# Performance work log

Hardware: AMD Instinct MI355X
Metric: run time of the kernel (lower is better)

Reference implementation:

```python
import jax
import jax.numpy as jnp
from jax import lax

D_MODEL = 1024
BATCH = 16
SEQ = 256
DEPTH = 4
DEC_BATCH = 4
DEC_SEQ = 1024
PAST_LEN = 256

GRID_W = 64
N_MIXERS = 3
N_MLA_LAYERS = (DEPTH + 2) // 3
N_GMLP_LAYERS = (DEPTH + 1) // 3
N_SWA_LAYERS = DEPTH // 3
ALPHA = (2.0 * DEPTH) ** 0.25
BETA = (8.0 * DEPTH) ** -0.25
MLA_HEADS = 8
MLA_Q_LORA = 384
MLA_KV_LORA = 256
MLA_NOPE = 128
MLA_ROPE = 64
MLA_V = 128
GM_FF = 6 * D_MODEL
GM_HALF = GM_FF // 2
GM_GROUPS = 8
CHUNK = 128
SWA_HEADS = 16
SWA_KV_HEADS = 4
SWA_HEAD_DIM = 64
WINDOW = 128
BAND = 128
N_EXPERTS = 16
EXPERT_FF = 2 * D_MODEL
EC_CAPACITY = 2
Q_BLOCK = 128
ROPE_BASE = 10000.0
NEG_INF = -1e30
EPS = 1e-6
F32 = jnp.float32


def rms_norm(x, gain):
    x32 = x.astype(F32)
    y = x32 * lax.rsqrt(jnp.mean(x32 * x32, axis=-1, keepdims=True) + EPS)
    return y.astype(x.dtype) * gain


def layer_norm(x, gain, bias=None):
    x32 = x.astype(F32)
    mu = jnp.mean(x32, axis=-1, keepdims=True)
    var = jnp.mean(jnp.square(x32 - mu), axis=-1, keepdims=True)
    y = ((x32 - mu) * lax.rsqrt(var + EPS)).astype(x.dtype) * gain
    return y if bias is None else y + bias


def modulation(cond, w, b):
    m = jax.nn.silu(cond) @ w + b
    return jnp.split(m[:, None, :], 6, axis=-1)


def axial_rope(x):
    L, d = x.shape[1], x.shape[-1]
    rows = L // GRID_W
    t_row = jnp.repeat(jnp.arange(rows), GRID_W).astype(F32)
    t_col = jnp.tile(jnp.arange(GRID_W), rows).astype(F32)
    n_freq = d // 4
    inv_freq = ROPE_BASE ** (-jnp.arange(n_freq, dtype=F32) / n_freq)

    def rot(xa, t):
        ang = t[:, None] * inv_freq[None, :]
        cos = jnp.cos(ang)[None, :, None, :]
        sin = jnp.sin(ang)[None, :, None, :]
        x1, x2 = jnp.split(xa, 2, axis=-1)
        return jnp.concatenate([x1 * cos - x2 * sin, x2 * cos + x1 * sin], axis=-1)

    xr, xc = jnp.split(x.astype(F32), 2, axis=-1)
    return jnp.concatenate([rot(xr, t_row), rot(xc, t_col)], axis=-1).astype(x.dtype)


def dense_attn(q, k, v, scale, sink=None):
    B, Lq, Hk, G, dk = q.shape
    nq = Lq // Q_BLOCK
    qb = jnp.moveaxis(q.reshape(B, nq, Q_BLOCK, Hk, G, dk), 1, 0)

    def one_block(qi):
        s = jnp.einsum('bqhgd,bkhd->bhgqk', qi, k).astype(F32) * scale
        if sink is not None:
            sk = jnp.broadcast_to(sink.astype(F32)[None, :, :, None, None], s.shape[:-1] + (1,))
            p = jax.nn.softmax(jnp.concatenate([s, sk], axis=-1), axis=-1)[..., :-1]
        else:
            p = jax.nn.softmax(s, axis=-1)
        return jnp.einsum('bhgqk,bkhd->bqhgd', p.astype(v.dtype), v)

    o = lax.map(one_block, qb)
    return jnp.moveaxis(o, 0, 1).reshape(B, Lq, Hk * G * v.shape[-1])


def window_attn(q, k, v, k_ctx, v_ctx, sink, scale):
    B, L, Hk, G, d = q.shape
    Lc = k_ctx.shape[1]
    nb = L // BAND
    qb = q.reshape(B, nb, BAND, Hk, G, d)

    def band(t):
        tp = jnp.pad(t, ((0, 0), (BAND, BAND), (0, 0), (0, 0))).reshape(B, nb + 2, BAND, Hk, t.shape[-1])
        return jnp.concatenate([tp[:, :-2], tp[:, 1:-1], tp[:, 2:]], axis=2)

    kb, vb = band(k), band(v)
    qi = jnp.arange(BAND)[:, None]
    kj = jnp.arange(3 * BAND)[None, :]
    rel = kj - BAND - qi
    kpos = jnp.arange(nb)[:, None, None] * BAND + kj[None] - BAND
    valid = (jnp.abs(rel) <= WINDOW)[None] & (kpos >= 0) & (kpos < L)

    s_loc = jnp.einsum('bnqhgd,bnkhd->bnhgqk', qb, kb).astype(F32) * scale
    s_loc = jnp.where(valid[None, :, None, None], s_loc, NEG_INF)
    s_ctx = jnp.einsum('bnqhgd,bchd->bnhgqc', qb, k_ctx).astype(F32) * scale
    s_sink = jnp.broadcast_to(sink.astype(F32)[None, None, :, :, None, None], s_loc.shape[:-1] + (1,))
    p = jax.nn.softmax(jnp.concatenate([s_loc, s_ctx, s_sink], axis=-1), axis=-1)
    p_loc = p[..., :3 * BAND].astype(v.dtype)
    p_ctx = p[..., 3 * BAND:3 * BAND + Lc].astype(v.dtype)
    o = (jnp.einsum('bnhgqk,bnkhd->bnqhgd', p_loc, vb)
         + jnp.einsum('bnhgqc,bchd->bnqhgd', p_ctx, v_ctx))
    return o.reshape(B, L, Hk * G * d)


def mla_project(h, w_in, q_gain, kv_gain, w_q_up):
    z = h @ w_in
    c_q, c_kv, k_pe = jnp.split(z, [MLA_Q_LORA, MLA_Q_LORA + MLA_KV_LORA], axis=-1)
    q = jnp.einsum('blr,rhd->blhd', rms_norm(c_q, q_gain), w_q_up)
    return q, rms_norm(c_kv, kv_gain), k_pe


def mla_keys_values(c_kv, k_pe, w_kv_up):
    kv = jnp.einsum('blr,rhd->blhd', c_kv, w_kv_up)
    k_nope, v = jnp.split(kv, [MLA_NOPE], axis=-1)
    k_rope = jnp.broadcast_to(k_pe[:, :, None, :], k_nope.shape[:3] + (MLA_ROPE,))
    return jnp.concatenate([k_nope, k_rope], axis=-1), v


def mla_context(h, w_in, q_gain, kv_gain, w_q_up, w_kv_up, w_out):
    q, c_kv, k_pe = mla_project(h, w_in, q_gain, kv_gain, w_q_up)
    k, v = mla_keys_values(c_kv, k_pe, w_kv_up)
    o = dense_attn(q[:, :, :, None, :], k, v, (MLA_NOPE + MLA_ROPE) ** -0.5)
    return o @ w_out, c_kv, k_pe


def mla_latent(h, ckv_ctx, kpe_ctx, w_in, q_gain, kv_gain, w_q_up, w_kv_up, w_out):
    q, c_kv, k_pe = mla_project(h, w_in, q_gain, kv_gain, w_q_up)
    q = jnp.concatenate([q[..., :MLA_NOPE], axial_rope(q[..., MLA_NOPE:])], axis=-1)
    k_pe = axial_rope(k_pe[:, :, None, :])[:, :, 0, :]
    k_lat, v_lat = mla_keys_values(c_kv, k_pe, w_kv_up)
    k_ctx, v_ctx = mla_keys_values(ckv_ctx, kpe_ctx, w_kv_up)
    k = jnp.concatenate([k_ctx, k_lat], axis=1)
    v = jnp.concatenate([v_ctx, v_lat], axis=1)
    o = dense_attn(q[:, :, :, None, :], k, v, (MLA_NOPE + MLA_ROPE) ** -0.5)
    return o @ w_out


def gmlp(h, w_in, v_gain, w_s, b_s, w_out):
    B, L, _ = h.shape
    z = jax.nn.gelu(h @ w_in)
    u, v = jnp.split(z, 2, axis=-1)
    v = layer_norm(v, v_gain)
    nc = L // CHUNK
    v = v.reshape(B, nc, CHUNK, GM_GROUPS, GM_HALF // GM_GROUPS)
    mixed = jnp.einsum('gnm,bkmgc->bkngc', w_s, v) + b_s.T[None, None, :, :, None]
    return (u * mixed.reshape(B, L, GM_HALF)) @ w_out


def swa_project(h, w_qkv):
    B, L, _ = h.shape
    qkv = h @ w_qkv
    q, k, v = jnp.split(qkv, [SWA_HEADS * SWA_HEAD_DIM, (SWA_HEADS + SWA_KV_HEADS) * SWA_HEAD_DIM], axis=-1)
    return (q.reshape(B, L, SWA_HEADS, SWA_HEAD_DIM),
            k.reshape(B, L, SWA_KV_HEADS, SWA_HEAD_DIM),
            v.reshape(B, L, SWA_KV_HEADS, SWA_HEAD_DIM))


def swa_context(h, w_qkv, sink, w_out):
    B, L, _ = h.shape
    q, k, v = swa_project(h, w_qkv)
    G = SWA_HEADS // SWA_KV_HEADS
    o = dense_attn(q.reshape(B, L, SWA_KV_HEADS, G, SWA_HEAD_DIM), k, v,
                   SWA_HEAD_DIM ** -0.5, sink.reshape(SWA_KV_HEADS, G))
    return o @ w_out, k, v


def swa_latent(h, k_ctx, v_ctx, w_qkv, sink, w_out):
    B, L, _ = h.shape
    q, k, v = swa_project(h, w_qkv)
    q, k = axial_rope(q), axial_rope(k)
    G = SWA_HEADS // SWA_KV_HEADS
    o = window_attn(q.reshape(B, L, SWA_KV_HEADS, G, SWA_HEAD_DIM), k, v, k_ctx, v_ctx,
                    sink.reshape(SWA_KV_HEADS, G), SWA_HEAD_DIM ** -0.5)
    return o @ w_out


def ec_moe(h, router, w_gate, w_up, w_down):
    x = h.reshape(-1, h.shape[-1])
    n_tok = x.shape[0]
    cap = EC_CAPACITY * n_tok // N_EXPERTS
    aff = jax.nn.softmax((x @ router).astype(F32), axis=-1)
    gate, idx = lax.top_k(aff.T, cap)
    xe = x[idx]
    hid = jax.nn.silu(jnp.einsum('ecd,edf->ecf', xe, w_gate)) * jnp.einsum('ecd,edf->ecf', xe, w_up)
    ye = jnp.einsum('ecf,efd->ecd', hid, w_down) * gate[..., None].astype(x.dtype)
    out = jnp.zeros_like(x).at[idx.reshape(-1)].add(ye.reshape(-1, x.shape[-1]))
    return out.reshape(h.shape)


def setup_inputs(seed: int = 0) -> dict:
    key = jax.random.key(seed)
    keys = jax.random.split(key, 40)
    counter = iter(range(40))

    def nrm(shape, scale=1.0):
        return jax.random.normal(keys[next(counter)], shape, F32) * scale

    d = D_MODEL
    return {
        'x_prompt': nrm((BATCH, SEQ, d)),
        'x_sample': nrm((DEC_BATCH, DEC_SEQ, d)),
        'cache_mla_ckv': nrm((DEC_BATCH, N_MLA_LAYERS, PAST_LEN, MLA_KV_LORA)),
        'cache_mla_kpe': nrm((DEC_BATCH, N_MLA_LAYERS, PAST_LEN, MLA_ROPE)),
        'cache_swa_k': nrm((DEC_BATCH, N_SWA_LAYERS, PAST_LEN, SWA_KV_HEADS, SWA_HEAD_DIM)),
        'cache_swa_v': nrm((DEC_BATCH, N_SWA_LAYERS, PAST_LEN, SWA_KV_HEADS, SWA_HEAD_DIM)),
        'c': nrm((DEC_BATCH, d)),
        'c_ctx': nrm((d,)),
        'mod_w': nrm((DEPTH, d, 6 * d), 0.5 * d ** -0.5),
        'mod_b': nrm((DEPTH, 6 * d), 0.02),
        'ln_gain': 1.0 + nrm((DEPTH, 2, d), 0.02),
        'ln_bias': nrm((DEPTH, 2, d), 0.02),
        'mla_w_in': nrm((N_MLA_LAYERS, d, MLA_Q_LORA + MLA_KV_LORA + MLA_ROPE), d ** -0.5),
        'mla_q_gain': 1.0 + nrm((N_MLA_LAYERS, MLA_Q_LORA), 0.02),
        'mla_kv_gain': 1.0 + nrm((N_MLA_LAYERS, MLA_KV_LORA), 0.02),
        'mla_w_q_up': nrm((N_MLA_LAYERS, MLA_Q_LORA, MLA_HEADS, MLA_NOPE + MLA_ROPE), MLA_Q_LORA ** -0.5),
        'mla_w_kv_up': nrm((N_MLA_LAYERS, MLA_KV_LORA, MLA_HEADS, MLA_NOPE + MLA_V), MLA_KV_LORA ** -0.5),
        'mla_w_out': nrm((N_MLA_LAYERS, MLA_HEADS * MLA_V, d), BETA * (MLA_HEADS * MLA_V) ** -0.5),
        'gm_w_in': nrm((N_GMLP_LAYERS, d, GM_FF), d ** -0.5),
        'gm_v_gain': 1.0 + nrm((N_GMLP_LAYERS, GM_HALF), 0.02),
        'gm_w_s': nrm((N_GMLP_LAYERS, GM_GROUPS, CHUNK, CHUNK), 0.5 * CHUNK ** -0.5),
        'gm_b_s': 1.0 + nrm((N_GMLP_LAYERS, GM_GROUPS, CHUNK), 0.1),
        'gm_w_out': nrm((N_GMLP_LAYERS, GM_HALF, d), BETA * GM_HALF ** -0.5),
        'swa_w_qkv': nrm((N_SWA_LAYERS, d, (SWA_HEADS + 2 * SWA_KV_HEADS) * SWA_HEAD_DIM), d ** -0.5),
        'swa_sink': nrm((N_SWA_LAYERS, SWA_HEADS), 0.5),
# ... rest of the reference not shown
```

## Files before the change

kernel.hip:

```cpp
#include <hip/hip_runtime.h>
#include <stdint.h>
#include <stdio.h>

#ifndef N_LAUNCH_PER_PHASE
#define N_LAUNCH_PER_PHASE 0
#endif

#define DEVI __device__ __forceinline__
#define LAS __attribute__((address_space(3)))
typedef unsigned short bf16_t;
typedef short bf16x8 __attribute__((ext_vector_type(8)));
typedef float f32x4 __attribute__((ext_vector_type(4)));
typedef float f32x2 __attribute__((ext_vector_type(2)));
typedef unsigned u32x4 __attribute__((ext_vector_type(4)));
typedef unsigned u32x2 __attribute__((ext_vector_type(2)));
typedef LAS unsigned char lds_t;

constexpr int D = 1024;
constexpr int NTOK = 8192, NPR = 4096;
constexpr int NROWS_KV = 9216;
constexpr int DEPTH = 4;
constexpr float ALPHA_F = 1.681792830507429f;
constexpr float EPS_F = 1e-6f;
constexpr float LOG2E = 1.4426950408889634f;
// ... 708 lines not shown
        float kp = z[640 + lane];
        if (row < NPR) {
            const int b = row >> 8, t = row & 255;
            *(f32x4*)(p.out + OUT_CKV + ((size_t)(b * 2 + j) * 256 + t) * 256 + lane * 4) = kn;
            p.out[OUT_KPE + ((size_t)(b * 2 + j) * 256 + t) * 64 + lane] = kp;
        } else {
            const int t = (row - NPR) & 1023;
            const int pos = lane < 32 ? (t >> 6) : (t & 63);
            const float cs = rope_tab[(pos * 16 + (lane & 15)) * 2], sn = rope_tab[(pos * 16 + (lane & 15)) * 2 + 1];
            const float other = __shfl_xor(kp, 16);
            kp = (lane & 16) ? (kp * cs + other * sn) : (kp * cs - other * sn);
        }
        p.KPE[(size_t)row * 64 + lane] = (bf16_t)(pk_bf16(kp, 0.f) & 0xffffu);
    }
}

DEVI void phase_ln_a(const Params& p, int layer, lds_t* lds, int bid, int nblk, int tid) {
    const int lane = tid & 63, wave = tid >> 6;
    LAS float* rt = (LAS float*)lds;
    const float* router = p.moe_router + (size_t)layer * 1024 * 16;
    __syncthreads();
    for (int i = tid; i < 4096; i += NTHREADS) {
        const f32x4 w = *(const f32x4*)(router + i * 4);
        const int k = i >> 2, e0 = (i & 3) * 4;
        rt[(e0 + 0) * 1024 + k] = w[0]; rt[(e0 + 1) * 1024 + k] = w[1]; rt[(e0 + 2) * 1024 + k] = w[2]; rt[(e0 + 3) * 1024 + k] = w[3];
    }
    __syncthreads();
    const float* lg = p.ln_gain + (layer * 2 + 0) * 1024; const float* lb = p.ln_bias + (layer * 2 + 0) * 1024;
    for (int r0 = (bid * 8 + wave) * 4; r0 < NTOK; r0 += nblk * 32) {
        const int cnd = cond_of_row(r0);
        const float* sh = modp(p, layer, cnd, 3); const float* scl = modp(p, layer, cnd, 4);
        f32x4 v[4][4];
        float mu[4], rs[4];
        const float* xres = layer ? p.X0 : (r0 < NPR ? p.x_prompt : p.x_sample - (size_t)NPR * D);
        const bf16_t* Y0 = (const bf16_t*)p.T; const bf16_t* Y1 = Y0 + (size_t)NTOK * D;
#pragma unroll
        for (int j = 0; j < 4; ++j)
#pragma unroll
            for (int i = 0; i < 4; ++i) {
                const size_t o = (size_t)(r0 + j) * D + lane * 4 + 256 * i;
                const u32x2 ya = *(const u32x2*)(Y0 + o), yb = *(const u32x2*)(Y1 + o);
                f32x4 yv; yv[0] = bf_lo(ya.x) + bf_lo(yb.x); yv[1] = bf_hi(ya.x) + bf_hi(yb.x); yv[2] = bf_lo(ya.y) + bf_lo(yb.y); yv[3] = bf_hi(ya.y) + bf_hi(yb.y);
                v[j][i] = *(const f32x4*)(xres + o) * ALPHA_F + yv;
            }
#pragma unroll
        for (int j = 0; j < 4; ++j) { float s = 0.f;
#pragma unroll
            for (int i = 0; i < 4; ++i) s += (v[j][i][0] + v[j][i][1]) + (v[j][i][2] + v[j][i][3]);
            mu[j] = s; }
#pragma unroll
        for (int j = 0; j < 4; ++j) mu[j] = wave_sum(mu[j]) * (1.0f / 1024.0f);
#pragma unroll
        for (int j = 0; j < 4; ++j) { float q = 0.f;
#pragma unroll
            for (int i = 0; i < 4; ++i) { v[j][i] = v[j][i] - mu[j]; q += (v[j][i][0] * v[j][i][0] + v[j][i][1] * v[j][i][1]) + (v[j][i][2] * v[j][i][2] + v[j][i][3] * v[j][i][3]); }
            rs[j] = q; }
#pragma unroll
        for (int j = 0; j < 4; ++j) rs[j] = rsqrtf(wave_sum(rs[j]) * (1.0f / 1024.0f) + EPS_F);
        float lgt[4][16];
#pragma unroll
        for (int j = 0; j < 4; ++j)
#pragma unroll
            for (int e = 0; e < 16; ++e) lgt[j][e] = 0.f;
#pragma unroll
        for (int i = 0; i < 4; ++i) {
            const int col = lane * 4 + 256 * i;
            const f32x4 g4 = *(const f32x4*)(lg + col), b4 = *(const f32x4*)(lb + col), sc4 = *(const f32x4*)(scl + col) + 1.0f, sh4 = *(const f32x4*)(sh + col);
            f32x4 h[4];
#pragma unroll
            for (int j = 0; j < 4; ++j) {
                const f32x4 x = v[j][i] * rs[j] * g4 + b4;
                *(f32x4*)(p.X1 + (size_t)(r0 + j) * D + col) = x;
                h[j] = x * sc4 + sh4;
                u32x2 o; o.x = pk_bf16(h[j][0], h[j][1]); o.y = pk_bf16(h[j][2], h[j][3]);
                *(u32x2*)(p.H2 + (size_t)(r0 + j) * D + col) = o;
            }
#pragma unroll
            for (int e = 0; e < 16; ++e) {
                const f32x4 rw = *(LAS f32x4*)(rt + e * 1024 + col);
#pragma unroll
                for (int j = 0; j < 4; ++j) lgt[j][e] += (h[j][0] * rw[0] + h[j][1] * rw[1]) + (h[j][2] * rw[2] + h[j][3] * rw[3]);
                if ((e & 3) == 3) __builtin_amdgcn_sched_barrier(0);
            }
        }
        float r1[4];
#pragma unroll
        for (int j = 0; j < 4; ++j) {
            float r8[8], r4[4], r2[2];
            { const bool hi = (lane & 32) != 0;
#pragma unroll
              for (int i = 0; i < 8; ++i) { const float keep = hi ? lgt[j][8 + i] : lgt[j][i], send = hi ? lgt[j][i] : lgt[j][8 + i]; r8[i] = keep + __shfl_xor(send, 32); } }
            { const bool hi = (lane & 16) != 0;
#pragma unroll
              for (int i = 0; i < 4; ++i) { const float keep = hi ? r8[4 + i] : r8[i], send = hi ? r8[i] : r8[4 + i]; r4[i] = keep + __shfl_xor(send, 16); } }
            { const bool hi = (lane & 8) != 0;
#pragma unroll
              for (int i = 0; i < 2; ++i) { const float keep = hi ? r4[2 + i] : r4[i], send = hi ? r4[i] : r4[2 + i]; r2[i] = keep + __shfl_xor(send, 8); } }
            { const bool hi = (lane & 4) != 0; const float keep = hi ? r2[1] : r2[0], send = hi ? r2[0] : r2[1]; r1[j] = keep + __shfl_xor(send, 4); }
        }
        const int e = ((lane >> 5) & 1) * 8 + ((lane >> 4) & 1) * 4 + ((lane >> 3) & 1) * 2 + ((lane >> 2) & 1);
#pragma unroll
        for (int j = 0; j < 4; ++j) {
            float r = r1[j];
            r += __shfl_xor(r, 2); r += __shfl_xor(r, 1);
            float mx = r;
// ... 45 lines not shown
            for (int i = 0; i < 8; ++i) c += key[i] >= cand ? 1 : 0;
            if (block_sum_i(c, red, tid) >= 512) thr = cand;
        }
        int cgt = 0, ceq = 0;
#pragma unroll
        for (int i = 0; i < 8; ++i) { cgt += key[i] > thr ? 1 : 0; ceq += key[i] == thr ? 1 : 0; }
        int ngt, neq;
        (void)block_excl_scan_i(cgt, red, tid, ngt);
        int tie_rank = block_excl_scan_i(ceq, red, tid, neq);
        const int need = 512 - ngt;
        int sel[8], cs = 0;
#pragma unroll
        for (int i = 0; i < 8; ++i) {
            const bool eq = key[i] == thr;
            sel[i] = (key[i] > thr || (eq && tie_rank < need)) ? 1 : 0;
            tie_rank += eq ? 1 : 0; cs += sel[i];
        }
        int tot;
        int slot = block_excl_scan_i(cs, red, tid, tot);
#pragma unroll
        for (int i = 0; i < 8; ++i) {
            const int t = grp * 4096 + tid * 8 + i;
            int sl = -1;
            if (sel[i]) { sl = grp * 512 + slot; ++slot; p.IDX[e * 1024 + sl] = t; p.GATEV[e * 1024 + sl] = __uint_as_float(key[i]); }
            p.SEL[(size_t)t * 16 + e] = sl;
        }
    }
}

DEVI void phase_ln_b(const Params& p, int layer, int bid, int nblk, int tid) {
    const int lane = tid & 63, wave = tid >> 6;
    const float* lg = p.ln_gain + (layer * 2 + 1) * 1024; const float* lb = p.ln_bias + (layer * 2 + 1) * 1024;
    const bool last = (layer == DEPTH - 1);
    float* xo = last ? p.out + OUT_Y : p.X0;
    const int stride = nblk * 8;
    int row = bid * 8 + wave;
    int seln = -1; f32x4 xn[4];
    if (row < NTOK) {
        if (lane < 16) seln = p.SEL[(size_t)row * 16 + lane];
#pragma unroll
        for (int i = 0; i < 4; ++i) xn[i] = *(const f32x4*)(p.X1 + (size_t)row * D + lane * 4 + 256 * i);
    }
    for (; row < NTOK; row += stride) {
        const int selv = seln;
        f32x4 v[4];
#pragma unroll
        for (int i = 0; i < 4; ++i) v[i] = xn[i];
        unsigned long long mask = __ballot(selv >= 0);
        f32x4 y[4];
#pragma unroll
        for (int i = 0; i < 4; ++i) y[i] = (f32x4){0.f, 0.f, 0.f, 0.f};
        while (mask) {
            const int e0 = __builtin_ctzll(mask); mask &= mask - 1;
            const int s0 = __builtin_amdgcn_readlane(selv, e0);
            const bf16_t* y0 = p.YE + ((size_t)e0 * 1024 + s0) * 1024 + lane * 4;
            const bool two = mask != 0;
            int e1 = e0, s1 = s0;
            if (two) { e1 = __builtin_ctzll(mask); mask &= mask - 1; s1 = __builtin_amdgcn_readlane(selv, e1); }
            const bf16_t* y1 = p.YE + ((size_t)e1 * 1024 + s1) * 1024 + lane * 4;
            u32x2 w0[4], w1[4];
#pragma unroll
            for (int i = 0; i < 4; ++i) { w0[i] = *(const u32x2*)(y0 + 256 * i); w1[i] = *(const u32x2*)(y1 + 256 * i); }
            const float f1 = two ? 1.0f : 0.0f;
#pragma unroll
            for (int i = 0; i < 4; ++i) {
                y[i][0] += bf_lo(w0[i].x) + f1 * bf_lo(w1[i].x); y[i][1] += bf_hi(w0[i].x) + f1 * bf_hi(w1[i].x);
                y[i][2] += bf_lo(w0[i].y) + f1 * bf_lo(w1[i].y); y[i][3] += bf_hi(w0[i].y) + f1 * bf_hi(w1[i].y);
            }
        }
        if (row + stride < NTOK) {
            seln = -1;
            if (lane < 16) seln = p.SEL[(size_t)(row + stride) * 16 + lane];
#pragma unroll
            for (int i = 0; i < 4; ++i) xn[i] = *(const f32x4*)(p.X1 + (size_t)(row + stride) * D + lane * 4 + 256 * i);
        }
        const int cnd = cond_of_row(row);
        const float* gt = modp(p, layer, cnd, 5);
        float s = 0.f;
#pragma unroll
        for (int i = 0; i < 4; ++i) {
            const int col = lane * 4 + 256 * i;
            v[i] = v[i] * ALPHA_F + *(const f32x4*)(gt + col) * y[i];
            s += (v[i][0] + v[i][1]) + (v[i][2] + v[i][3]);
        }
        s = wave_sum(s);
        const float mu = s * (1.0f / 1024.0f);
        float q = 0.f;
#pragma unroll
        for (int i = 0; i < 4; ++i) { v[i] = v[i] - mu; q += (v[i][0] * v[i][0] + v[i][1] * v[i][1]) + (v[i][2] * v[i][2] + v[i][3] * v[i][3]); }
        q = wave_sum(q);
        const float rs = rsqrtf(q * (1.0f / 1024.0f) + EPS_F);
        const float* sh = modp(p, last ? layer : layer + 1, cnd, 0); const float* scl = modp(p, last ? layer : layer + 1, cnd, 1);
#pragma unroll
        for (int i = 0; i < 4; ++i) {
            const int col = lane * 4 + 256 * i;
            const f32x4 x = v[i] * rs * *(const f32x4*)(lg + col) + *(const f32x4*)(lb + col);
            *(f32x4*)(xo + (size_t)row * D + col) = x;
            if (!last) {
                const f32x4 h = x * (*(const f32x4*)(scl + col) + 1.0f) + *(const f32x4*)(sh + col);
                u32x2 o; o.x = pk_bf16(h[0], h[1]); o.y = pk_bf16(h[2], h[3]);
                *(u32x2*)(p.H + (size_t)row * D + col) = o;
            }
        }
    }
}

constexpr int GBM = 128;
constexpr int GBM2 = 256;
DEVI int xcd_first_unit(int bid, int nblk) { return (nblk & 7) ? bid : (bid & 7) * (nblk >> 3) + (bid >> 3); }
struct RowLin { const bf16_t* base; unsigned ld; DEVI unsigned offset(int r) const { return (unsigned)r * ld; } };
struct RowGather { const bf16_t* base; const int* idx; DEVI unsigned offset(int r) const { return (unsigned)(idx[r] & 8191) * 1024u; } };
struct RowClamp { const bf16_t* base; unsigned ld; int r0, rmax; DEVI unsigned offset(int r) const { int q = r0 + r; if (q > rmax) q = rmax; return (unsigned)q * ld; } };
struct RowKv { const bf16_t* base; int n0, isv; DEVI unsigned offset(int r) const { const int n = n0 + r; return (unsigned)((n >> 7) * 256 + isv * 128 + (n & 127)) * 256u; } };
struct GDesc { RowLin rf; WLin wl; unsigned ldw; int nk; };
struct WUp { const float* base; int kv; DEVI const float* operator()(int lane) const { return kv ? base + (lane >> 5) * 256 + ((4 * lane) & 127) : base + 4 * lane; } };
struct GDescUp { RowLin rf; WUp wl; unsigned ldw; };
struct WClamp { const float* base; int col0; DEVI const float* operator()(int lane) const { int c = col0 + 4 * lane; if (c > 700) c = 700; return base + c; } };
struct WLinP { const float* base; DEVI const float* operator()(int lane) const { const int r = 4 * lane; return base + 32 * (r >> 5) + 8 * ((r & 15) >> 2) + 4 * ((r >> 4) & 1); } };
struct WMoe { const float* gate; const float* up; size_t off; DEVI const float* operator()(int lane) const { const int r = 4 * lane, sub = r >> 5;
    const unsigned long long ga = (unsigned long long)gate, ua = (unsigned long long)up, mk = 0ull - (unsigned long long)(sub & 1);
    return (const float*)(ga ^ ((ga ^ ua) & mk)) + off + 32 * (sub >> 1) + 8 * ((r & 15) >> 2) + 4 * ((r >> 4) & 1); } };

DEVI void st_bf16x4(bf16_t* dst, f32x4 v) { u32x2 o; o.x = pk_bf16(v[0], v[1]); o.y = pk_bf16(v[2], v[3]); *(u32x2*)dst = o; }

template <int TM> DEVI void rope_tile(f32x4 (&acc)[TM][4], int row0  , int lane) {
    const int r16 = lane & 15, g = lane >> 4;
#pragma unroll
    for (int mb = 0; mb < TM; ++mb) {
        const int t = (row0 + mb * 16 + r16 - NPR) & 1023;
        const int prow = t >> 6, pcol = t & 63;
#pragma unroll
        for (int r = 0; r < 4; ++r) {
            const int f = 4 * g + r;
            const float c1 = rope_tab[(prow * 16 + f) * 2], s1 = rope_tab[(prow * 16 + f) * 2 + 1];
            const float c2 = rope_tab[(pcol * 16 + f) * 2], s2 = rope_tab[(pcol * 16 + f) * 2 + 1];
            const float a1 = acc[mb][0][r], a2 = acc[mb][1][r], b1 = acc[mb][2][r], b2 = acc[mb][3][r];
            acc[mb][0][r] = a1 * c1 - a2 * s1; acc[mb][1][r] = a2 * c1 + a1 * s1;
            acc[mb][2][r] = b1 * c2 - b2 * s2; acc[mb][3][r] = b2 * c2 + b1 * s2;
        }
        __builtin_amdgcn_sched_barrier(0);
    }
}

template <int BM> struct EpiZ { float* Z; int m0, n0;
    DEVI void operator()(const f32x4 (&acc)[BM / 32][4], int wr, int wc, int lane) const {
        const int r16 = lane & 15, g = lane >> 4;
#pragma unroll
        for (int mb = 0; mb < BM / 32; ++mb) { const int row = m0 + wr * (BM / 2) + mb * 16 + r16;
#pragma unroll
            for (int nb = 0; nb < 4; ++nb) { const int col = n0 + wc * 64 + nb * 16 + 4 * g; if (col < 704) *(f32x4*)(Z + (size_t)row * 704 + col) = acc[mb][nb]; } }
    } };
DEVI void phase_mla_win(const Params& p, int j, lds_t* lds, int bid, int nblk, int tid) {
    constexpr int MT = NTOK / GBM, NU = MT * 3;
    for (int u = xcd_first_unit(bid, nblk); u < NU; u += nblk) {
        const int mt = u % MT, nt = u / MT;
        RowLin rf{p.H + (size_t)mt * GBM * 1024, 1024u};
        RowClamp wf{p.WTI + (size_t)j * 704 * 1024, 1024u, nt * 256, 703};
        EpiZ<GBM> epi{p.Z, mt * GBM, nt * 256};
        gemm_unit_bb3<GBM, true>(lds, rf, wf, 16, epi, tid);
    }
}

template <int NPM, int NPN, int GM, int GN>
struct SchedGrid { const bf16_t* A; const bf16_t* B; int v0, G; size_t tileA, tileB;
    static_assert(NPM % GM == 0 && NPN % GN == 0, "unit grid");
    DEVI bool next(int i, pg8::Unit& u) const {
        const int L = __builtin_amdgcn_readfirstlane(i * G + v0); if (L >= NPM * NPN) return false;
        constexpr int NGM = NPM / GM;
        const int g = L / (GM * GN), w = L % (GM * GN); u.pm = (g % NGM) * GM + (w % GM); u.pn = (g / NGM) * GN + (w / GM); u.aux = 0; return true; }
    DEVI void ptrs(const pg8::Unit& u, const char*& a, const char*& b) const { a = (const char*)(A + (size_t)u.pm * tileA); b = (const char*)(B + (size_t)u.pn * tileB); }
};
DEVI int rot_unit(int v, int off, int G) { int r = v - off; if (r < 0) r += G; return r; }
struct EpiMlaQ { static constexpr bool PERM = false; bf16_t* Q; float scale;
    DEVI void operator()(const f32x4 (&acc)[2][2][4][2], const pg8::Unit& u, int wr, int wc, int fr_in, int fq_in) const {
        int ln = fr_in | (fq_in << 4); asm volatile("" : "+v"(ln));
#pragma unroll
        for (int bj = 0; bj < 2; ++bj) {
            const int c0 = u.pn * 256 + bj * 128 + wc * 32;
            const int gi = (c0 % 192) >> 5;
            const bool rope = (u.pm >= 16) && (gi >= 4);
#pragma unroll
            for (int ai = 0; ai < 2; ++ai)
#pragma unroll
                for (int m = 0; m < 4; ++m) { asm volatile("" : "+v"(ln)); const int fr = ln & 15, fq = ln >> 4;
                    const int row = u.pm * 256 + ai * 128 + wr * 64 + m * 16 + fr;
                    f32x4 x1 = acc[ai][bj][m][0], x2 = acc[ai][bj][m][1];
                    if (rope) { const int t = (row - NPR) & 1023, pos = (gi == 4) ? (t >> 6) : (t & 63);
#pragma unroll
                        for (int j = 0; j < 4; ++j) { const f32x2 cs = *(const f32x2*)(rope_tab + (pos * 16 + 4 * fq + j) * 2);
                            const float a = x1[j], b = x2[j]; x1[j] = a * cs.x - b * cs.y; x2[j] = b * cs.x + a * cs.y; } }
                    bf16_t* dst = Q + (size_t)row * 1536 + c0 + 4 * fq;
                    st_bf16x4(dst, x1 * scale); st_bf16x4(dst + 16, x2 * scale);
                    __builtin_amdgcn_sched_barrier(0); }
        }
    } };
struct EpiMlaK { static constexpr bool PERM = true; bf16_t* KN;
    DEVI void operator()(const f32x4 (&acc)[2][2][4][2], const pg8::Unit& u, int wr, int wc, int fr_in, int fq_in) const {
        int ln = fr_in | (fq_in << 4); asm volatile("" : "+v"(ln));
        const int fr = ln & 15, fq = ln >> 4;
#pragma unroll
        for (int ai = 0; ai < 2; ++ai)
#pragma unroll
            for (int m = 0; m < 4; ++m) { const int row = u.pm * 256 + ai * 128 + wr * 64 + m * 16 + fr;
#pragma unroll
                for (int bj = 0; bj < 2; ++bj) { const f32x4 a = acc[ai][bj][m][0], b = acc[ai][bj][m][1];
// ... 91 lines not shown
        for (int bj = 0; bj < 2; ++bj) {
            f32x4 s0 = (f32x4){0.f, 0.f, 0.f, 0.f}, s1 = s0, q0 = s0, q1 = s0;
            const int cpos = u.pn * 256 + bj * 128 + wc * 32 + 8 * fq;
#pragma unroll
            for (int ai = 0; ai < 2; ++ai)
#pragma unroll
                for (int m = 0; m < 4; ++m) { const int r = u.pm * 256 + ai * 128 + wr * 64 + m * 16 + fr;
                    f32x4 a = acc[ai][bj][m][0], b = acc[ai][bj][m][1];
#pragma unroll
                    for (int j = 0; j < 4; ++j) { a[j] = gelu_tanh_f(a[j]); b[j] = gelu_tanh_f(b[j]); }
                    u32x4 w; w.x = pk_bf16(a[0], a[1]); w.y = pk_bf16(a[2], a[3]); w.z = pk_bf16(b[0], b[1]); w.w = pk_bf16(b[2], b[3]);
                    if (!vhalf) *(u32x4*)(U + (size_t)r * 3072 + cpos) = w;
                    else { s0 += a; q0 += a * a; s1 += b; q1 += b * b; *(u32x4*)(GVT + ((size_t)(cpos >> 7) * 3072 + r) * 128 + (cpos & 127)) = w; }
                    __builtin_amdgcn_sched_barrier(0); }
            if (vhalf) {
#pragma unroll
                for (int o = 1; o < 16; o <<= 1)
#pragma unroll
                    for (int j = 0; j < 4; ++j) { s0[j] += __shfl_xor(s0[j], o); q0[j] += __shfl_xor(q0[j], o); s1[j] += __shfl_xor(s1[j], o); q1[j] += __shfl_xor(q1[j], o); }
                if (fr == 0) { const int part = u.pm * 2 + wr;
#pragma unroll
                    for (int j = 0; j < 4; ++j) { f32x2 w2; w2.x = s0[j]; w2.y = q0[j]; *(f32x2*)(GST + ((size_t)(cpos + j) * 24 + part) * 2) = w2;
                                                  f32x2 w3; w3.x = s1[j]; w3.y = q1[j]; *(f32x2*)(GST + ((size_t)(cpos + 4 + j) * 24 + part) * 2) = w3; } }
            }
            __builtin_amdgcn_sched_barrier(0);
        }
    } };
DEVI void phase_gm_win(const Params& p, lds_t* lds, int bid, int nblk, int tid) {
    SchedGmWin S{p.H, p.WTGI, xcd_first_unit(bid, nblk), nblk};
    EpiGmWin E{p.U, p.GVT, p.GST};
    pg8::gemm_phase(lds, 1024, 16, S, E, tid);
}

template <int BM> struct EpiSQ { bf16_t* Q; int m0, n0; float scale;
    DEVI void operator()(f32x4 (&acc)[BM / 32][4], int wr, int wc, int lane) const {
        const int r16 = lane & 15, g = lane >> 4;
        if (m0 >= NPR) rope_tile<BM / 32>(acc, m0 + wr * (BM / 2), lane);
#pragma unroll
        for (int mb = 0; mb < BM / 32; ++mb) { const int row = m0 + wr * (BM / 2) + mb * 16 + r16;
#pragma unroll
            for (int nb = 0; nb < 4; ++nb) st_bf16x4(Q + (size_t)row * 1024 + n0 + wc * 64 + nb * 16 + 4 * g, acc[mb][nb] * scale); }
    } };
template <int BM> struct EpiSK { bf16_t* SK; float* out; int m0;
    DEVI void operator()(f32x4 (&acc)[BM / 32][4], int wr, int wc, int lane) const {
        const int r16 = lane & 15, g = lane >> 4;
        if (m0 >= NPR) rope_tile<BM / 32>(acc, m0 + wr * (BM / 2), lane);
#pragma unroll
        for (int mb = 0; mb < BM / 32; ++mb) { const int row = m0 + wr * (BM / 2) + mb * 16 + r16;
#pragma unroll
            for (int nb = 0; nb < 4; ++nb) { const int col = wc * 64 + nb * 16 + 4 * g;
                if (m0 < NPR) *(f32x4*)(out + OUT_SK + (size_t)row * 256 + col) = acc[mb][nb];
                st_bf16x4(SK + (size_t)row * 256 + col, acc[mb][nb]); } }
    } };
template <int BM> struct EpiSV { bf16_t* SVTP; bf16_t* SVTS; float* out; int m0;
    DEVI void operator()(const f32x4 (&acc)[BM / 32][4], int wr, int wc, int lane) const {
        const int r16 = lane & 15, g = lane >> 4;
#pragma unroll
        for (int mb = 0; mb < BM / 32; ++mb) { const int row = m0 + wr * (BM / 2) + mb * 16 + 4 * g;
            bf16_t* dst; size_t ldk;
            if (row < NPR) { dst = SVTP + (size_t)(row >> 8) * (4 * 64 * 256) + (row & 255); ldk = 256; }
            else { dst = SVTS + (size_t)((row - NPR) >> 10) * (4 * 64 * 1280) + 256 + ((row - NPR) & 1023); ldk = 1280; }
#pragma unroll
            for (int nb = 0; nb < 4; ++nb) { const int col = wc * 64 + nb * 16 + r16;
                st_bf16x4(dst + (size_t)col * ldk, acc[mb][nb]);
                if (row < NPR) {
#pragma unroll
                    for (int r = 0; r < 4; ++r) out[OUT_SV + (size_t)(row + r) * 256 + col] = acc[mb][nb][r]; } } }
    } };
DEVI void phase_swa_qkv(const Params& p, lds_t* lds, int bid, int nblk, int tid) {
    constexpr int MT = NTOK / GBM2, NU = MT * 6;
    for (int u = xcd_first_unit(bid, nblk); u < NU; u += nblk) {
        const int mt = u % MT, nt = u / MT;
        RowLin rf{p.H + (size_t)mt * GBM2 * 1024, 1024u};
        RowLin wf{p.WTSQ + (size_t)nt * 256 * 1024, 1024u};
        if (nt < 4) { EpiSQ<GBM2> epi{p.Q, mt * GBM2, nt * 256, 0.125f * LOG2E}; gemm_unit_bb<GBM2, true>(lds, rf, wf, 16, epi, tid); }
        else if (nt == 4) { EpiSK<GBM2> epi{p.SK, p.out, mt * GBM2}; gemm_unit_bb<GBM2, true>(lds, rf, wf, 16, epi, tid); }
        else { EpiSV<GBM2> epi{p.SVTP, p.SVTS, p.out, mt * GBM2}; gemm_unit_bb<GBM2, false>(lds, rf, wf, 16, epi, tid); }
    }
}

template <int BM> struct EpiHid { bf16_t* HID; int e, mt, nt;
    DEVI void operator()(const f32x4 (&acc)[BM / 32][4], int wr, int wc, int lane) const {
        const int r16 = lane & 15, g = lane >> 4;
#pragma unroll
        for (int mb = 0; mb < BM / 32; ++mb) { const size_t row = (size_t)e * 1024 + mt * BM + wr * (BM / 2) + mb * 16 + r16;
            u32x4 w;
            { const f32x4 gv = acc[mb][0], uv = acc[mb][2]; w.x = pk_bf16(silu_f(gv[0]) * uv[0], silu_f(gv[1]) * uv[1]); w.y = pk_bf16(silu_f(gv[2]) * uv[2], silu_f(gv[3]) * uv[3]); }
            { const f32x4 gv = acc[mb][1], uv = acc[mb][3]; w.z = pk_bf16(silu_f(gv[0]) * uv[0], silu_f(gv[1]) * uv[1]); w.w = pk_bf16(silu_f(gv[2]) * uv[2], silu_f(gv[3]) * uv[3]); }
            *(u32x4*)(HID + row * 2048 + nt * 128 + wc * 32 + 8 * g) = w; }
    } };
template <int DBG = 0> DEVI void phase_moe_up(const Params& p, int layer, lds_t* lds, int bid, int nblk, int tid) {
    constexpr int MT = 1024 / GBM2, NU = 16 * MT * 16;
#define DEC_MU(u_, rf_, wf_) do { const int e_ = (u_) / (MT * 16), w_ = (u_) % (MT * 16), mt_ = w_ % MT, nt_ = w_ / MT; \
        rf_ = RowGather{p.H2, p.IDX + e_ * 1024 + mt_ * GBM2}; wf_ = WMoe{p.moe_w_gate, p.moe_w_up, ((size_t)layer * 16 + e_) * 1024 * 2048 + nt_ * 128}; } while (0)
    int u = xcd_first_unit(bid, nblk);
    RowGather rf, rfn; WMoe wf, wfn;
    for (; u < NU; u += nblk) {
        const int e = u / (MT * 16), w = u % (MT * 16), mt = w % MT, nt = w / MT;
        DEC_MU(u, rf, wf);
        EpiHid<GBM2> epi{p.HID, e, mt, nt};
        gemm_unit<GBM2, true>(lds, rf, wf, 2048u, 16, epi, tid);
    }
#undef DEC_MU
}
template <int BM> struct EpiYe { bf16_t* YE; const float* GATEV; int e, mt, nt;
    DEVI void operator()(const f32x4 (&acc)[BM / 32][4], int wr, int wc, int lane) const {
        const int r16 = lane & 15, g = lane >> 4;
#pragma unroll
        for (int mb = 0; mb < BM / 32; ++mb) { const size_t row = (size_t)e * 1024 + mt * BM + wr * (BM / 2) + mb * 16 + r16;
            const float gt = GATEV[row];
// ... 263 lines not shown
                    const int col = grp * 384 + cs * 128 + wc * 32 + nb * 16 + 4 * g;
                    const f32x4 gn = *(const f32x4*)(p.gm_v_gain + col);
                    const u32x2 uw = *(const u32x2*)(p.U + row * 3072 + col);
                    f32x4 t;
                    t[0] = bf_lo(uw.x) * (gn[0] * (acc[mb][nb][0] - bp) + bs);
                    t[1] = bf_hi(uw.x) * (gn[1] * (acc[mb][nb][1] - bp) + bs);
                    t[2] = bf_lo(uw.y) * (gn[2] * (acc[mb][nb][2] - bp) + bs);
                    t[3] = bf_hi(uw.y) * (gn[3] * (acc[mb][nb][3] - bp) + bs);
                    st_bf16x4(p.TT + row * 3072 + col, t);
                }
            }
        }
    }
}

constexpr int N_PHASES = 2 + 10 * DEPTH;
__global__ void __launch_bounds__(NTHREADS, 2) fwd_kernel(Params p_kernarg) {
    extern __shared__ __attribute__((aligned(16))) unsigned char smem[];
    lds_t* lds = (lds_t*)smem;
    const int tid0 = threadIdx.x, bid0 = blockIdx.x, nblk0 = gridDim.x;
    const int wave0 = __builtin_amdgcn_readfirstlane(tid0 >> 6);
    volatile LAS unsigned* misc = (volatile LAS unsigned*)(lds + LDS_MAIN);
    if (tid0 == 0) { misc[0] = 0u; misc[1] = 0u; misc[2] = 0u; misc[3] = 0u; }
    __syncthreads();
    typedef const __attribute__((address_space(4))) Params* kparams_t;
    kparams_t pp = (kparams_t)__builtin_amdgcn_kernarg_segment_ptr();
    const int lo = (int)pp->ph_lo, hi = (int)pp->ph_hi;
    XcdBarrier bar; bar.bar = pp->bar; bar.x = 0; bar.st = misc;
    if (hi - lo > 1) bar = xcd_barrier_post(bar.bar, misc);
#define IN(k) (lo <= (k) && (k) < hi)
#ifndef REP_MASK
#define REP_MASK 0
#endif
#define RUN(k, knext, cls, body) do { if (IN(k)) { { asm volatile("" : "+s"(pp)); Params p; __builtin_memcpy(&p, pp, sizeof(Params)); \
        unsigned zz = 0u; asm volatile("" : "+s"(zz)); int tid = wave0 * 64 + (int)__builtin_amdgcn_mbcnt_hi(~0u, __builtin_amdgcn_mbcnt_lo(~0u, zz)), bid = bid0, nblk = nblk0; asm volatile("" : "+v"(tid)); asm volatile("" : "+s"(bid), "+s"(nblk)); body; \
        if ((REP_MASK) & (cls)) { asm volatile("" : "+v"(tid)); body; } } if (IN(knext)) { xcd_barrier(bar); if ((REP_MASK) & 8192) xcd_barrier(bar); } } } while (0)
    RUN(0, 1, 64, { phase_modulation(p, lds, bid, nblk, tid); phase_wconv(p, lds, bid, nblk, tid); });
    RUN(1, 2, 512, phase_prep(p, bid, nblk, tid));
#pragma unroll 1
    for (int li = 0; li < DEPTH; ++li) {
        const int kind = li % 3, j = li / 3, base = 2 + 10 * li;
        if (kind == 0) {
            RUN(base + 0, base + 1, 32, phase_mla_win(p, j, lds, bid, nblk, tid));
            RUN(base + 1, base + 2, 1024, phase_mla_norm(p, j, bid, nblk, tid));
            RUN(base + 2, base + 3, 32, phase_mla_up(p, j, lds, bid, nblk, tid));
            RUN(base + 3, base + 4, 16, phase_mla_attn(p, lds, bid, nblk, tid));
            RUN(base + 4, base + 5, 8, phase_out_proj(p, li, p.O, 1024, p.WTO + (size_t)j * 1024 * 1024, lds, bid, nblk, tid));
        } else if (kind == 1) {
            RUN(base + 0, base + 1, 4, phase_gm_win(p, lds, bid, nblk, tid));
            RUN(base + 1, base + 2, 128, phase_gm_spatial(p, lds, bid, nblk, tid));
            RUN(base + 2, base + 5, 8, phase_out_proj(p, li, p.TT, 3072, p.WTGO, lds, bid, nblk, tid));
        } else {
            RUN(base + 0, base + 1, 32, phase_swa_qkv(p, lds, bid, nblk, tid));
            RUN(base + 1, base + 2, 16, phase_swa_attn(p, lds, bid, nblk, tid));
            RUN(base + 2, base + 5, 8, phase_out_proj(p, li, p.O, 1024, p.WTSO, lds, bid, nblk, tid));
        }
        RUN(base + 5, base + 6, 2048, phase_ln_a(p, li, lds, bid, nblk, tid));
        RUN(base + 6, base + 7, 256, phase_topk(p, lds, bid, nblk, tid));
        RUN(base + 7, base + 8, 1, phase_moe_up(p, li, lds, bid, nblk, tid));
        RUN(base + 8, base + 9, 2, phase_moe_down(p, li, lds, bid, nblk, tid));
        RUN(base + 9, base + 10, 4096, phase_ln_b(p, li, bid, nblk, tid));
    }
#undef IN
#undef RUN
}

#ifdef PROBE_V
__global__ void __launch_bounds__(NTHREADS, 2) probe_kernel(Params p) {
    extern __shared__ __attribute__((aligned(16))) unsigned char smem[];
    lds_t* lds = (lds_t*)smem;
    const int tid = threadIdx.x, bid = blockIdx.x, nblk = gridDim.x;
#if PROBE_V < 1000
    if (PROBE_V == 1) phase_mla_attn(p, lds, bid, nblk, tid);
    else if (PROBE_V == 2) phase_swa_attn(p, lds, bid, nblk, tid);
    else if (PROBE_V == 3) phase_gm_spatial(p, lds, bid, nblk, tid);
    else if (PROBE_V == 4) phase_ln_a(p, 3, lds, bid, nblk, tid);
    else if (PROBE_V == 5) phase_mla_up(p, 1, lds, bid, nblk, tid);
    else phase_moe_up<0>(p, 0, lds, bid, nblk, tid);
#else
    const int lane = tid & 63, wave = tid >> 6;
    const int u0 = xcd_first_unit(bid, nblk);
    f32x4 acc = (f32x4){0.f, 0.f, 0.f, 0.f};
    for (int u = u0; u < 1024; u += nblk) {
        const int e = u >> 6, w = u & 63, nt = w >> 2;
        const float* wp = p.moe_w_gate + (size_t)e * 1024 * 2048 + nt * 128 + 4 * lane + (size_t)(8 * wave) * 2048;
        const bf16_t* xp = p.H2 + (size_t)((u * 37 + wave * 8 + (lane >> 3)) & 8191) * 1024 + (lane & 7) * 8;
// ... 77 lines not shown
```

Measured before the change: 2.160 ms.

## Store residual stream in bf16 and move SWA QKV onto pg8 scheduled GEMM

The residual buffers X0/X1 between the two layer norms are now stored and loaded as bf16 instead of fp32, which halves the memory traffic in ln_a and ln_b. The SWA QKV projection is rewritten to use the pg8 scheduled-grid GEMM, with new Q/K and V epilogues and XCD slot partitioning, replacing the older per-unit gemm_unit_bb loop. The REP_N and REP_MASK class changes add profiling repetition hooks. Rounding the residual stream to bf16 reduces precision across layers.

Result: no change. 2.144 ms (-0.8%).

```diff
diff --git a/kernel.hip b/kernel.hip
--- a/kernel.hip
+++ b/kernel.hip
@@ -764,7 +764,8 @@
         const float* sh = modp(p, layer, cnd, 3); const float* scl = modp(p, layer, cnd, 4);
         f32x4 v[4][4];
         float mu[4], rs[4];
-        const float* xres = layer ? p.X0 : (r0 < NPR ? p.x_prompt : p.x_sample - (size_t)NPR * D);
+        const float* xin = (r0 < NPR ? p.x_prompt : p.x_sample - (size_t)NPR * D);
+        const bf16_t* X0b = (const bf16_t*)p.X0;
         const bf16_t* Y0 = (const bf16_t*)p.T; const bf16_t* Y1 = Y0 + (size_t)NTOK * D;
 #pragma unroll
         for (int j = 0; j < 4; ++j)
@@ -773,7 +774,10 @@
                 const size_t o = (size_t)(r0 + j) * D + lane * 4 + 256 * i;
                 const u32x2 ya = *(const u32x2*)(Y0 + o), yb = *(const u32x2*)(Y1 + o);
                 f32x4 yv; yv[0] = bf_lo(ya.x) + bf_lo(yb.x); yv[1] = bf_hi(ya.x) + bf_hi(yb.x); yv[2] = bf_lo(ya.y) + bf_lo(yb.y); yv[3] = bf_hi(ya.y) + bf_hi(yb.y);
-                v[j][i] = *(const f32x4*)(xres + o) * ALPHA_F + yv;
+                f32x4 xr;
+                if (layer) { const u32x2 xb = *(const u32x2*)(X0b + o); xr[0] = bf_lo(xb.x); xr[1] = bf_hi(xb.x); xr[2] = bf_lo(xb.y); xr[3] = bf_hi(xb.y); }
+                else xr = *(const f32x4*)(xin + o);
+                v[j][i] = xr * ALPHA_F + yv;
             }
 #pragma unroll
         for (int j = 0; j < 4; ++j) { float s = 0.f;
@@ -802,7 +806,7 @@
 #pragma unroll
             for (int j = 0; j < 4; ++j) {
                 const f32x4 x = v[j][i] * rs[j] * g4 + b4;
-                *(f32x4*)(p.X1 + (size_t)(r0 + j) * D + col) = x;
+                { u32x2 xo; xo.x = pk_bf16(x[0], x[1]); xo.y = pk_bf16(x[2], x[3]); *(u32x2*)((bf16_t*)p.X1 + (size_t)(r0 + j) * D + col) = xo; }
                 h[j] = x * sc4 + sh4;
                 u32x2 o; o.x = pk_bf16(h[j][0], h[j][1]); o.y = pk_bf16(h[j][2], h[j][3]);
                 *(u32x2*)(p.H2 + (size_t)(r0 + j) * D + col) = o;
@@ -914,20 +918,20 @@
     const int lane = tid & 63, wave = tid >> 6;
     const float* lg = p.ln_gain + (layer * 2 + 1) * 1024; const float* lb = p.ln_bias + (layer * 2 + 1) * 1024;
     const bool last = (layer == DEPTH - 1);
-    float* xo = last ? p.out + OUT_Y : p.X0;
+    float* xo = p.out + OUT_Y; bf16_t* X0b = (bf16_t*)p.X0; const bf16_t* X1b = (const bf16_t*)p.X1;
     const int stride = nblk * 8;
     int row = bid * 8 + wave;
-    int seln = -1; f32x4 xn[4];
+    int seln = -1; u32x2 xn[4];
     if (row < NTOK) {
         if (lane < 16) seln = p.SEL[(size_t)row * 16 + lane];
 #pragma unroll
-        for (int i = 0; i < 4; ++i) xn[i] = *(const f32x4*)(p.X1 + (size_t)row * D + lane * 4 + 256 * i);
+        for (int i = 0; i < 4; ++i) xn[i] = *(const u32x2*)(X1b + (size_t)row * D + lane * 4 + 256 * i);
     }
     for (; row < NTOK; row += stride) {
         const int selv = seln;
         f32x4 v[4];
 #pragma unroll
-        for (int i = 0; i < 4; ++i) v[i] = xn[i];
+        for (int i = 0; i < 4; ++i) { v[i][0] = bf_lo(xn[i].x); v[i][1] = bf_hi(xn[i].x); v[i][2] = bf_lo(xn[i].y); v[i][3] = bf_hi(xn[i].y); }
         unsigned long long mask = __ballot(selv >= 0);
         f32x4 y[4];
 #pragma unroll
@@ -954,7 +958,7 @@
             seln = -1;
             if (lane < 16) seln = p.SEL[(size_t)(row + stride) * 16 + lane];
 #pragma unroll
-            for (int i = 0; i < 4; ++i) xn[i] = *(const f32x4*)(p.X1 + (size_t)(row + stride) * D + lane * 4 + 256 * i);
+            for (int i = 0; i < 4; ++i) xn[i] = *(const u32x2*)(X1b + (size_t)(row + stride) * D + lane * 4 + 256 * i);
         }
         const int cnd = cond_of_row(row);
         const float* gt = modp(p, layer, cnd, 5);
@@ -977,8 +981,9 @@
         for (int i = 0; i < 4; ++i) {
             const int col = lane * 4 + 256 * i;
             const f32x4 x = v[i] * rs * *(const f32x4*)(lg + col) + *(const f32x4*)(lb + col);
-            *(f32x4*)(xo + (size_t)row * D + col) = x;
-            if (!last) {
+            if (last) *(f32x4*)(xo + (size_t)row * D + col) = x;
+            else {
+                { u32x2 xb; xb.x = pk_bf16(x[0], x[1]); xb.y = pk_bf16(x[2], x[3]); *(u32x2*)(X0b + (size_t)row * D + col) = xb; }
                 const f32x4 h = x * (*(const f32x4*)(scl + col) + 1.0f) + *(const f32x4*)(sh + col);
                 u32x2 o; o.x = pk_bf16(h[0], h[1]); o.y = pk_bf16(h[2], h[3]);
                 *(u32x2*)(p.H + (size_t)row * D + col) = o;
@@ -1043,6 +1048,10 @@
     }
 }
 
+DEVI int xcd_slot(int v, int nblk, int lo, int cnt, int& G) {
+    if (nblk == 256) { G = 1 << 20; const int i = ((v & 31) - lo) & 31; return i < cnt ? (v >> 5) * cnt + i : (1 << 20); }
+    G = nblk; return v; }
+DEVI int rot_unit(int v, int off, int G) { int r = v - off; if (r < 0) r += G; return r; }
 template <int NPM, int NPN, int GM, int GN>
 struct SchedGrid { const bf16_t* A; const bf16_t* B; int v0, G; size_t tileA, tileB;
     static_assert(NPM % GM == 0 && NPN % GN == 0, "unit grid");
@@ -1052,7 +1061,6 @@
         const int g = L / (GM * GN), w = L % (GM * GN); u.pm = (g % NGM) * GM + (w % GM); u.pn = (g / NGM) * GN + (w / GM); u.aux = 0; return true; }
     DEVI void ptrs(const pg8::Unit& u, const char*& a, const char*& b) const { a = (const char*)(A + (size_t)u.pm * tileA); b = (const char*)(B + (size_t)u.pn * tileB); }
 };
-DEVI int rot_unit(int v, int off, int G) { int r = v - off; if (r < 0) r += G; return r; }
 struct EpiMlaQ { static constexpr bool PERM = false; bf16_t* Q; float scale;
     DEVI void operator()(const f32x4 (&acc)[2][2][4][2], const pg8::Unit& u, int wr, int wc, int fr_in, int fq_in) const {
         int ln = fr_in | (fq_in << 4); asm volatile("" : "+v"(ln));
@@ -1210,50 +1218,66 @@
     pg8::gemm_phase(lds, 1024, 16, S, E, tid);
 }
 
-template <int BM> struct EpiSQ { bf16_t* Q; int m0, n0; float scale;
-    DEVI void operator()(f32x4 (&acc)[BM / 32][4], int wr, int wc, int lane) const {
-        const int r16 = lane & 15, g = lane >> 4;
-        if (m0 >= NPR) rope_tile<BM / 32>(acc, m0 + wr * (BM / 2), lane);
-#pragma unroll
-        for (int mb = 0; mb < BM / 32; ++mb) { const int row = m0 + wr * (BM / 2) + mb * 16 + r16;
-#pragma unroll
-            for (int nb = 0; nb < 4; ++nb) st_bf16x4(Q + (size_t)row * 1024 + n0 + wc * 64 + nb * 16 + 4 * g, acc[mb][nb] * scale); }
+struct EpiSwaQK { static constexpr bool PERM = false; bf16_t* Q; bf16_t* SK; float* out; float scale;
+    DEVI void operator()(const f32x4 (&acc)[2][2][4][2], const pg8::Unit& u, int wr, int wc, int fr_in, int fq_in) const {
+        int ln = fr_in | (fq_in << 4); asm volatile("" : "+v"(ln));
+        const bool isk = (u.pn == 4), rope = (u.pm >= 16), kout = isk && !rope;
+        bf16_t* dstb = isk ? SK : Q + u.pn * 256; const unsigned ld = isk ? 256u : 1024u; const float sc = isk ? 1.f : scale;
+        const int gi = wc & 1;
+#pragma unroll
+        for (int bj = 0; bj < 2; ++bj) {
+            const int c0 = bj * 128 + wc * 32;
+#pragma unroll
+            for (int ai = 0; ai < 2; ++ai)
+#pragma unroll
+                for (int m = 0; m < 4; ++m) { asm volatile("" : "+v"(ln)); const int fr = ln & 15, fq = ln >> 4;
+                    const int row = u.pm * 256 + ai * 128 + wr * 64 + m * 16 + fr;
+                    f32x4 x1 = acc[ai][bj][m][0], x2 = acc[ai][bj][m][1];
+                    if (rope) { const int t = (row - NPR) & 1023, pos = gi ? (t & 63) : (t >> 6);
+#pragma unroll
+                        for (int j = 0; j < 4; ++j) { const f32x2 cs = *(const f32x2*)(rope_tab + (pos * 16 + 4 * fq + j) * 2);
+                            const float a = x1[j], b = x2[j]; x1[j] = a * cs.x - b * cs.y; x2[j] = b * cs.x + a * cs.y; } }
+                    const unsigned o = (unsigned)row * ld + c0 + 4 * fq;
+                    if (kout) { float* po = out + OUT_SK + (size_t)row * 256 + c0 + 4 * fq; *(f32x4*)po = x1; *(f32x4*)(po + 16) = x2; }
+                    st_bf16x4(dstb + o, x1 * sc); st_bf16x4(dstb + o + 16, x2 * sc);
+                    __builtin_amdgcn_sched_barrier(0); }
+        }
     } };
-template <int BM> struct EpiSK { bf16_t* SK; float* out; int m0;
-    DEVI void operator()(f32x4 (&acc)[BM / 32][4], int wr, int wc, int lane) const {
-        const int r16 = lane & 15, g = lane >> 4;
-        if (m0 >= NPR) rope_tile<BM / 32>(acc, m0 + wr * (BM / 2), lane);
-#pragma unroll
-        for (int mb = 0; mb < BM / 32; ++mb) { const int row = m0 + wr * (BM / 2) + mb * 16 + r16;
-#pragma unroll
-            for (int nb = 0; nb < 4; ++nb) { const int col = wc * 64 + nb * 16 + 4 * g;
-                if (m0 < NPR) *(f32x4*)(out + OUT_SK + (size_t)row * 256 + col) = acc[mb][nb];
-                st_bf16x4(SK + (size_t)row * 256 + col, acc[mb][nb]); } }
-    } };
-template <int BM> struct EpiSV { bf16_t* SVTP; bf16_t* SVTS; float* out; int m0;
-    DEVI void operator()(const f32x4 (&acc)[BM / 32][4], int wr, int wc, int lane) const {
-        const int r16 = lane & 15, g = lane >> 4;
-#pragma unroll
-        for (int mb = 0; mb < BM / 32; ++mb) { const int row = m0 + wr * (BM / 2) + mb * 16 + 4 * g;
-            bf16_t* dst; size_t ldk;
-            if (row < NPR) { dst = SVTP + (size_t)(row >> 8) * (4 * 64 * 256) + (row & 255); ldk = 256; }
-            else { dst = SVTS + (size_t)((row - NPR) >> 10) * (4 * 64 * 1280) + 256 + ((row - NPR) & 1023); ldk = 1280; }
-#pragma unroll
-            for (int nb = 0; nb < 4; ++nb) { const int col = wc * 64 + nb * 16 + r16;
-                st_bf16x4(dst + (size_t)col * ldk, acc[mb][nb]);
-                if (row < NPR) {
-#pragma unroll
-                    for (int r = 0; r < 4; ++r) out[OUT_SV + (size_t)(row + r) * 256 + col] = acc[mb][nb][r]; } } }
+struct EpiSwaV { static constexpr bool PERM = true; bf16_t* SVTP; bf16_t* SVTS; float* out;
+    DEVI void operator()(const f32x4 (&acc)[2][2][4][2], const pg8::Unit& u, int wr, int wc, int fr_in, int fq_in) const {
+        int ln = fr_in | (fq_in << 4); asm volatile("" : "+v"(ln));
+        const int fr = ln & 15, fq = ln >> 4;
+        const int R0 = u.pn * 256;
+        bf16_t* base; unsigned ldk;
+        if (R0 < NPR) { base = SVTP + (size_t)(R0 >> 8) * (4 * 64 * 256); ldk = 256; }
+        else { base = SVTS + (size_t)((R0 - NPR) >> 10) * (4 * 64 * 1280) + 256 + ((R0 - NPR) & 1023); ldk = 1280; }
+#pragma unroll
+        for (int ai = 0; ai < 2; ++ai)
+#pragma unroll
+            for (int m = 0; m < 4; ++m) { const unsigned r = (unsigned)(ai * 128 + wr * 64 + m * 16 + fr);
+#pragma unroll
+                for (int bj = 0; bj < 2; ++bj) { const f32x4 a = acc[ai][bj][m][0], b = acc[ai][bj][m][1];
+                    const unsigned c = (unsigned)(bj * 128 + wc * 32 + 8 * fq);
+                    u32x4 w; w.x = pk_bf16(a[0], a[1]); w.y = pk_bf16(a[2], a[3]); w.z = pk_bf16(b[0], b[1]); w.w = pk_bf16(b[2], b[3]);
+                    *(u32x4*)(base + (r * ldk + c)) = w;
+                    if (R0 < NPR) { float* po = out + OUT_SV + (size_t)(R0 + c) * 256 + r;
+#pragma unroll
+                        for (int i = 0; i < 4; ++i) { po[i * 256] = a[i]; po[(i + 4) * 256] = b[i]; } } }
+                __builtin_amdgcn_sched_barrier(0); }
     } };
 DEVI void phase_swa_qkv(const Params& p, lds_t* lds, int bid, int nblk, int tid) {
-    constexpr int MT = NTOK / GBM2, NU = MT * 6;
-    for (int u = xcd_first_unit(bid, nblk); u < NU; u += nblk) {
-        const int mt = u % MT, nt = u / MT;
-        RowLin rf{p.H + (size_t)mt * GBM2 * 1024, 1024u};
-        RowLin wf{p.WTSQ + (size_t)nt * 256 * 1024, 1024u};
-        if (nt < 4) { EpiSQ<GBM2> epi{p.Q, mt * GBM2, nt * 256, 0.125f * LOG2E}; gemm_unit_bb<GBM2, true>(lds, rf, wf, 16, epi, tid); }
-        else if (nt == 4) { EpiSK<GBM2> epi{p.SK, p.out, mt * GBM2}; gemm_unit_bb<GBM2, true>(lds, rf, wf, 16, epi, tid); }
-        else { EpiSV<GBM2> epi{p.SVTP, p.SVTS, p.out, mt * GBM2}; gemm_unit_bb<GBM2, false>(lds, rf, wf, 16, epi, tid); }
+    int v = xcd_first_unit(bid, nblk);
+    const int wid = __builtin_amdgcn_readfirstlane(tid >> 6);
+    {   int G; const int v0 = xcd_slot(v, nblk, 0, 20, G);
+        SchedGrid<32, 5, 4, 5> S{p.H, p.WTSQ, v0, G, (size_t)256 * 1024, (size_t)256 * 1024};
+        EpiSwaQK E{p.Q, p.SK, p.out, 0.125f * LOG2E};
+        pg8::gemm_phase(lds, 1024, 16, S, E, tid);
+    }
+    tid = wid * 64 + lane_id_fresh(); asm volatile("" : "+s"(v)); __builtin_amdgcn_sched_barrier(0);
+    {   int G; const int v0 = xcd_slot(v, nblk, 20, 4, G);
+        SchedGrid<1, 32, 1, 4> S{p.WTSQ + (size_t)1280 * 1024, p.H, v0, G, (size_t)256 * 1024, (size_t)256 * 1024};
+        EpiSwaV E{p.SVTP, p.SVTS, p.out};
+        pg8::gemm_phase(lds, 1024, 16, S, E, tid);
     }
 }
 
@@ -1583,9 +1607,12 @@
 #ifndef REP_MASK
 #define REP_MASK 0
 #endif
+#ifndef REP_N
+#define REP_N 1
+#endif
 #define RUN(k, knext, cls, body) do { if (IN(k)) { { asm volatile("" : "+s"(pp)); Params p; __builtin_memcpy(&p, pp, sizeof(Params)); \
         unsigned zz = 0u; asm volatile("" : "+s"(zz)); int tid = wave0 * 64 + (int)__builtin_amdgcn_mbcnt_hi(~0u, __builtin_amdgcn_mbcnt_lo(~0u, zz)), bid = bid0, nblk = nblk0; asm volatile("" : "+v"(tid)); asm volatile("" : "+s"(bid), "+s"(nblk)); body; \
-        if ((REP_MASK) & (cls)) { asm volatile("" : "+v"(tid)); body; } } if (IN(knext)) { xcd_barrier(bar); if ((REP_MASK) & 8192) xcd_barrier(bar); } } } while (0)
+        if ((REP_MASK) & (cls)) { _Pragma("unroll 1") for (int rr = 0; rr < REP_N; ++rr) { asm volatile("" : "+v"(tid)); body; } } } if (IN(knext)) { xcd_barrier(bar); if ((REP_MASK) & 8192) xcd_barrier(bar); } } } while (0)
     RUN(0, 1, 64, { phase_modulation(p, lds, bid, nblk, tid); phase_wconv(p, lds, bid, nblk, tid); });
     RUN(1, 2, 512, phase_prep(p, bid, nblk, tid));
 #pragma unroll 1
@@ -1594,7 +1621,7 @@
         if (kind == 0) {
             RUN(base + 0, base + 1, 32, phase_mla_win(p, j, lds, bid, nblk, tid));
             RUN(base + 1, base + 2, 1024, phase_mla_norm(p, j, bid, nblk, tid));
-            RUN(base + 2, base + 3, 32, phase_mla_up(p, j, lds, bid, nblk, tid));
+            RUN(base + 2, base + 3, 32768, phase_mla_up(p, j, lds, bid, nblk, tid));
             RUN(base + 3, base + 4, 16, phase_mla_attn(p, lds, bid, nblk, tid));
             RUN(base + 4, base + 5, 8, phase_out_proj(p, li, p.O, 1024, p.WTO + (size_t)j * 1024 * 1024, lds, bid, nblk, tid));
         } else if (kind == 1) {
@@ -1602,7 +1629,7 @@
             RUN(base + 1, base + 2, 128, phase_gm_spatial(p, lds, bid, nblk, tid));
             RUN(base + 2, base + 5, 8, phase_out_proj(p, li, p.TT, 3072, p.WTGO, lds, bid, nblk, tid));
         } else {
-            RUN(base + 0, base + 1, 32, phase_swa_qkv(p, lds, bid, nblk, tid));
+            RUN(base + 0, base + 1, 16384, phase_swa_qkv(p, lds, bid, nblk, tid));
             RUN(base + 1, base + 2, 16, phase_swa_attn(p, lds, bid, nblk, tid));
             RUN(base + 2, base + 5, 8, phase_out_proj(p, li, p.O, 1024, p.WTSO, lds, bid, nblk, tid));
         }
```
